# Performance work log

Measured on AMD Instinct MI355X. Metric: run time of the kernel, lower is better.

The kernel has to match this reference:

```python
import jax, jax.numpy as jnp
from jax import lax

D_MODEL = 1024
BATCH = 4
SEQ = 8192
DEPTH = 2

PLE_DIM = 256
NSA_HEADS = 8
NSA_HEAD_DIM = 64
NSA_GROUPS = 2
NSA_Q_PER_GROUP = NSA_HEADS // NSA_GROUPS
CMP_BLOCK = 32
CMP_STRIDE = 16
CMP_HIDDEN = 4 * NSA_HEAD_DIM
SLC_BLOCK = 64
N_SELECT = 16
WINDOW = 512
Q_BLOCK = 128
RET_HEADS = 4
RET_HEAD_DIM = 128
RET_CHUNK = 128
ROPE_BASE = 10000.0
D_FF = 4 * D_MODEL
EPS = 1e-6
MASK_VALUE = -1e30
FORCE_SCORE = 1e4

NSA_Q_W = NSA_HEADS * NSA_HEAD_DIM
NSA_KV_W = NSA_GROUPS * NSA_HEAD_DIM
NSA_GATE_W = 3 * NSA_HEADS
RET_W = RET_HEADS * RET_HEAD_DIM
IN_SPLITS = (NSA_Q_W, NSA_KV_W, NSA_KV_W, NSA_KV_W, NSA_KV_W, NSA_KV_W, NSA_KV_W, NSA_GATE_W,
             RET_W, RET_W, RET_W, RET_W, D_MODEL, D_MODEL)
D_IN = sum(IN_SPLITS)


def split_cols(z, sizes):
    out = []
    off = 0
    for s in sizes:
        out.append(z[..., off:off + s])
        off += s
    return out


def rmsnorm(x, g):
    xf = x.astype(jnp.float32)
    y = xf * lax.rsqrt(jnp.mean(xf * xf, axis=-1, keepdims=True) + EPS)
    return (y * g.astype(jnp.float32)).astype(x.dtype)


def rms_noaffine(x):
    xf = x.astype(jnp.float32)
    return xf * lax.rsqrt(jnp.mean(xf * xf, axis=-1, keepdims=True) + EPS)


def masked_softmax(s, mask):
    s = jnp.where(mask, s, MASK_VALUE)
    m = jnp.max(s, axis=-1, keepdims=True)
    e = jnp.exp(s - m) * mask
    return e / jnp.maximum(jnp.sum(e, axis=-1, keepdims=True), 1e-30)


def rope(x, pos):
    half = x.shape[-1] // 2
    inv = ROPE_BASE ** (-jnp.arange(half, dtype=jnp.float32) / half)
    ang = pos[:, None] * inv[None, :]
    cos = jnp.cos(ang)[:, None, :]
    sin = jnp.sin(ang)[:, None, :]
    x1 = x[..., :half].astype(jnp.float32)
    x2 = x[..., half:].astype(jnp.float32)
    return jnp.concatenate([x1 * cos - x2 * sin, x1 * sin + x2 * cos], axis=-1)


def nsa_mixer(q_in, kc_in, vc_in, ks_in, vs_in, kw_in, vw_in, gate_logits,
              qn_g, kn_g, pos_k, pos_v, w1_k, w2_k, w1_v, w2_v):
    B, S = q_in.shape[:2]
    G, Hg, dh = NSA_GROUPS, NSA_Q_PER_GROUP, NSA_HEAD_DIM
    dtype = q_in.dtype
    scale = dh ** -0.5
    q = rmsnorm(q_in.reshape(B, S, G, Hg, dh).transpose(0, 2, 3, 1, 4), qn_g)

    def kv_heads(z):
        return z.reshape(B, S, G, dh).transpose(0, 2, 1, 3)

    k_c, v_c = kv_heads(kc_in), kv_heads(vc_in)
    k_s, v_s = rmsnorm(kv_heads(ks_in), kn_g), kv_heads(vs_in)
    k_w, v_w = rmsnorm(kv_heads(kw_in), kn_g), kv_heads(vw_in)
    gates = jax.nn.sigmoid(gate_logits.astype(jnp.float32)).reshape(B, S, 3, G, Hg).transpose(0, 3, 4, 1, 2)

    nc = S // CMP_STRIDE
    starts = jnp.arange(nc) * CMP_STRIDE
    idx = jnp.minimum(starts[:, None] + jnp.arange(CMP_BLOCK)[None, :], S - 1)
    cmp_end = starts + CMP_BLOCK - 1

    def compress(z, pos, w1, w2):
        zb = (z[:, :, idx] + pos).reshape(B, G, nc, CMP_BLOCK * dh)
        return jax.nn.gelu(zb @ w1) @ w2

    k_cmp = rmsnorm(compress(k_c, pos_k, w1_k, w2_k), kn_g)
    v_cmp = compress(v_c, pos_v, w1_v, w2_v)

    ns = S // SLC_BLOCK
    n_sel = min(N_SELECT, ns)
    ratio = SLC_BLOCK // CMP_STRIDE
    k_blk = k_s.reshape(B, G, ns, SLC_BLOCK, dh)
    v_blk = v_s.reshape(B, G, ns, SLC_BLOCK, dh)
    b_ix = jnp.arange(B)[:, None, None, None]
    g_ix = jnp.arange(G)[None, :, None, None]

    pad = ((0, 0), (0, 0), (WINDOW, 0), (0, 0))
    k_w_pad = jnp.pad(k_w, pad)
    v_w_pad = jnp.pad(v_w, pad)

    def query_block(c):
        q0 = c * Q_BLOCK
        qc = lax.dynamic_slice_in_dim(q, q0, Q_BLOCK, axis=3)
        gc = lax.dynamic_slice_in_dim(gates, q0, Q_BLOCK, axis=3)
        t = q0 + jnp.arange(Q_BLOCK)

        s = jnp.einsum('bghqd,bgnd->bghqn', qc, k_cmp).astype(jnp.float32) * scale
        p_cmp = masked_softmax(s, cmp_end[None, :] <= t[:, None])
        o_cmp = jnp.einsum('bghqn,bgnd->bghqd', p_cmp.astype(dtype), v_cmp)

        imp = jnp.sum(p_cmp, axis=2).reshape(B, G, Q_BLOCK, ns, ratio)
        imp_blk = jnp.sum(imp, axis=-1) + jnp.pad(imp[..., :-1, -1], ((0, 0), (0, 0), (0, 0), (1, 0)))
        blk = jnp.arange(ns)[None, :]
        cur = (t // SLC_BLOCK)[:, None]
        forced = (blk == 0) | (blk == cur) | (blk == cur - 1)
        score = jnp.where(forced, FORCE_SCORE, imp_blk)
        score = jnp.where(blk > cur, MASK_VALUE, score)
        _, sel = lax.top_k(score, n_sel)
        ks = k_blk[b_ix, g_ix, sel]
        vs = v_blk[b_ix, g_ix, sel]
        kpos = sel[..., None] * SLC_BLOCK + jnp.arange(SLC_BLOCK)
        smask = (kpos <= t[:, None, None]).reshape(B, G, Q_BLOCK, n_sel * SLC_BLOCK)[:, :, None]
        s = jnp.einsum('bghqd,bgqnkd->bghqnk', qc, ks).astype(jnp.float32) * scale
        p_slc = masked_softmax(s.reshape(B, G, Hg, Q_BLOCK, n_sel * SLC_BLOCK), smask)
        o_slc = jnp.einsum('bghqnk,bgqnkd->bghqd',
                           p_slc.reshape(B, G, Hg, Q_BLOCK, n_sel, SLC_BLOCK).astype(dtype), vs)

        kw = lax.dynamic_slice_in_dim(k_w_pad, q0, Q_BLOCK + WINDOW, axis=2)
        vw = lax.dynamic_slice_in_dim(v_w_pad, q0, Q_BLOCK + WINDOW, axis=2)
        wpos = q0 - WINDOW + jnp.arange(Q_BLOCK + WINDOW)
        dist = t[:, None] - wpos[None, :]
        wmask = (dist >= 0) & (dist < WINDOW) & (wpos[None, :] >= 0)
        s = jnp.einsum('bghqd,bgkd->bghqk', qc, kw).astype(jnp.float32) * scale
        p_win = masked_softmax(s, wmask)
        o_win = jnp.einsum('bghqk,bgkd->bghqd', p_win.astype(dtype), vw)

        return gc[..., 0:1] * o_cmp + gc[..., 1:2] * o_slc + gc[..., 2:3] * o_win

    out = lax.map(query_block, jnp.arange(S // Q_BLOCK))
    return out.transpose(1, 0, 4, 2, 3, 5).reshape(B, S, NSA_Q_W).astype(dtype)


def retention(q_in, k_in, v_in, g_in):
    B, S = q_in.shape[:2]
    H, dk, C = RET_HEADS, RET_HEAD_DIM, RET_CHUNK
    dtype = q_in.dtype
    pos = jnp.arange(S, dtype=jnp.float32)
    q = rope(q_in.reshape(B, S, H, dk), pos)
    k = rope(k_in.reshape(B, S, H, dk), pos) * (dk ** -0.5)
    v = v_in.reshape(B, S, H, dk).astype(jnp.float32)
    nch = S // C

    def chunks(z):
        return z.reshape(B, nch, C, H, dk).transpose(0, 3, 1, 2, 4)

    qc, kc, vc = chunks(q), chunks(k), chunks(v)
    gamma = 1.0 - 2.0 ** (-5.0 - jnp.arange(H, dtype=jnp.float32))
    lg = jnp.log(gamma)
    n = jnp.arange(C, dtype=jnp.float32)
    diff = n[:, None] - n[None, :]
    decay = jnp.where(diff >= 0, jnp.exp(lg[:, None, None] * jnp.maximum(diff, 0.0)), 0.0)
    xi = jnp.exp(lg[:, None] * (n + 1.0))[None, :, None, :, None]
    zeta = jnp.exp(lg[:, None] * (C - 1.0 - n))[None, :, None, :, None]
    g_chunk = jnp.exp(lg * C)[None, :, None, None]

    inner = jnp.einsum('bhcnd,bhcmd->bhcnm', qc, kc) * decay[None, :, None]
    inner = jnp.einsum('bhcnm,bhcme->bhcne', inner, vc)
    kv = jnp.einsum('bhcmd,bhcme->cbhde', kc * zeta, vc)

    def step(R, kv_c):
        return g_chunk * R + kv_c, R

    _, R_prev = lax.scan(step, jnp.zeros((B, H, dk, dk), jnp.float32), kv)
    cross = jnp.einsum('bhcnd,cbhde->bhcne', qc * xi, R_prev)
    y = rms_noaffine(inner + cross)
    y = y.transpose(0, 2, 3, 1, 4).reshape(B, S, RET_W)
    return (jax.nn.silu(g_in.astype(jnp.float32)) * y).astype(dtype)


def setup_inputs(seed: int = 0) -> dict:
    key = jax.random.key(seed)
    ks = jax.random.split(key, 21)
    f32 = jnp.float32

    def nrm(k, shape, scale):
        return jax.random.normal(k, shape, f32) * scale

    def gain(k, shape):
        return 1.0 + 0.1 * jax.random.normal(k, shape, f32)

    dh = NSA_HEAD_DIM
    return {
        "x": nrm(ks[0], (BATCH, SEQ, D_MODEL), 1.0),
        "p": nrm(ks[1], (DEPTH, BATCH, SEQ, PLE_DIM), 1.0),
        "norm_mix": gain(ks[2], (DEPTH, D_MODEL)),
        "w_in": nrm(ks[3], (DEPTH, D_MODEL, D_IN), D_MODEL ** -0.5),
        "nsa_q_norm": gain(ks[4], (DEPTH, dh)),
        "nsa_k_norm": gain(ks[5], (DEPTH, dh)),
        "cmp_pos_k": nrm(ks[6], (DEPTH, CMP_BLOCK, dh), 0.1),
        "cmp_pos_v": nrm(ks[7], (DEPTH, CMP_BLOCK, dh), 0.1),
        "cmp_w1_k": nrm(ks[8], (DEPTH, CMP_BLOCK * dh, CMP_HIDDEN), (CMP_BLOCK * dh) ** -0.5),
        "cmp_w2_k": nrm(ks[9], (DEPTH, CMP_HIDDEN, dh), CMP_HIDDEN ** -0.5),
        "cmp_w1_v": nrm(ks[10], (DEPTH, CMP_BLOCK * dh, CMP_HIDDEN), (CMP_BLOCK * dh) ** -0.5),
        "cmp_w2_v": nrm(ks[11], (DEPTH, CMP_HIDDEN, dh), CMP_HIDDEN ** -0.5),
        "w_up_nsa": nrm(ks[12], (DEPTH, NSA_Q_W, D_MODEL), NSA_Q_W ** -0.5),
        "w_up_ret": nrm(ks[13], (DEPTH, RET_W, D_MODEL), RET_W ** -0.5),
        "w_out": nrm(ks[14], (DEPTH, D_MODEL, D_MODEL), D_MODEL ** -0.5),
        "norm_mlp": gain(ks[15], (DEPTH, D_MODEL)),
        "w_ff1": nrm(ks[16], (DEPTH, D_MODEL, D_FF), D_MODEL ** -0.5),
        "w_ff2": nrm(ks[17], (DEPTH, D_FF, D_MODEL), D_FF ** -0.5),
        "norm_ple": gain(ks[18], (DEPTH, D_MODEL)),
        "w_ple": nrm(ks[19], (DEPTH, PLE_DIM, D_MODEL), PLE_DIM ** -0.5),
        "w_ple_gate": nrm(ks[20], (DEPTH, D_MODEL, D_MODEL), D_MODEL ** -0.5),
    }


def reference(x, p, norm_mix, w_in, nsa_q_norm, nsa_k_norm, cmp_pos_k, cmp_pos_v,
              cmp_w1_k, cmp_w2_k, cmp_w1_v, cmp_w2_v, w_up_nsa, w_up_ret, w_out,
              norm_mlp, w_ff1, w_ff2, norm_ple, w_ple, w_ple_gate):
    for i in range(DEPTH):
        h = rmsnorm(x, norm_mix[i])
        z = h @ w_in[i]
        (q_a, kc, vc, ks_, vs_, kw, vw, g_nsa, rq, rk, rv, rg, merge_a, merge_b) = split_cols(z, IN_SPLITS)
        y_a = nsa_mixer(q_a, kc, vc, ks_, vs_, kw, vw, g_nsa, nsa_q_norm[i], nsa_k_norm[i],
                        cmp_pos_k[i], cmp_pos_v[i], cmp_w1_k[i], cmp_w2_k[i], cmp_w1_v[i], cmp_w2_v[i]) @ w_up_nsa[i]
        y_b = retention(rq, rk, rv, rg) @ w_up_ret[i]
        mix = jax.nn.sigmoid(merge_a) * y_a + jax.nn.sigmoid(merge_b) * y_b
        x = x + mix @ w_out[i]
        h = rmsnorm(x, norm_mlp[i])
        x = x + jnp.square(jax.nn.relu(h @ w_ff1[i])) @ w_ff2[i]
        gate = jax.nn.sigmoid(rmsnorm(x, norm_ple[i]) @ w_ple_gate[i])
        x = x + gate * (p[i] @ w_ple[i])
    return x
```

## Files before the change

### kernel.hip

```cpp
#include <hip/hip_runtime.h>
#include <hip/hip_cooperative_groups.h>
#include <cstdio>
#include <cstdint>
namespace cg = cooperative_groups;

typedef __attribute__((ext_vector_type(8))) short bf16x8;
typedef __attribute__((ext_vector_type(4))) float f32x4;
typedef unsigned short bf16_t;
typedef __attribute__((ext_vector_type(4))) unsigned u32x4;
#define DI __device__ __forceinline__

#define T_TOK 32768
#define SEQ 8192
#define DM 1024
#define ZS 5400
#define C_Q 0
#define C_KC 512
#define C_VC 640
#define C_KS 768
#define C_VS 896
#define C_KW 1024
#define C_VW 1152
#define C_GT 1280
#define C_RQ 1304
#define C_RK 1816
#define C_RV 2328
#define C_RG 2840
#define C_MA 3352
#define C_MB 4376
#define NPAD_IN 5504
#define TS 8256

#define W_IN 0
#define W_C1K 5636096
#define W_C1V 6160384
#define W_UPA 6684672
#define W_UPR 7208960
#define W_OUT 7733248
#define W_FF1 8781824
#define W_FF2 12976128
#define W_PLE 17170432
#define W_PG 17432576
#define W_LAYER 18481152

#define O_WT 0ull
#define O_ROPE 36962304ull
#define O_BIAS 41156608ull
#define O_HID 41160704ull
#define O_KCMP 45355008ull
#define O_VCMPT 45879296ull
#define O_VST 46403584ull
#define O_VWT 54857728ull
#define O_RVT 63311872ull
#define O_KZT 97128448ull
#define O_Z 130945024ull
#define O_ONSA 484839424ull
#define O_BAR 518393856ull
#define BAR_BYTES 13824
#define O_KVD 518407680ull
#define O_RP 535184896ull
#define WS_NEED 536233472ull
#define DYN_LDS 131072

struct Params {
  const float* x; const float* p; const float* norm_mix; const float* w_in;
  const float* nsa_q_norm; const float* nsa_k_norm; const float* cmp_pos_k; const float* cmp_pos_v;
  const float* cmp_w1_k; const float* cmp_w2_k; const float* cmp_w1_v; const float* cmp_w2_v;
  const float* w_up_nsa; const float* w_up_ret; const float* w_out; const float* norm_mlp;
  const float* w_ff1; const float* w_ff2; const float* norm_ple; const float* w_ple; const float* w_ple_gate;
  float* out; char* ws;
};

DI unsigned pack2(float a, float b) {
  typedef __attribute__((ext_vector_type(2))) __bf16 bf2;
  typedef __attribute__((ext_vector_type(2))) float f2;
  f2 v = {a, b};
  bf2 r = __builtin_convertvector(v, bf2);
  return __builtin_bit_cast(unsigned, r);
}
DI bf16_t f2bf(float a) { return (bf16_t)(pack2(a, 0.f) & 0xffffu); }
DI float bf2f(bf16_t h) { return __uint_as_float(((unsigned)h) << 16); }
DI float bflo(unsigned u) { return __uint_as_float(u << 16); }
DI float bfhi(unsigned u) { return __uint_as_float(u & 0xffff0000u); }
DI float shx(float v, int mask, int lane) {
  return __int_as_float(__builtin_amdgcn_ds_bpermute((lane ^ mask) << 2, __float_as_int(v)));
}
DI uint32_t shxu(uint32_t v, int mask, int lane) {
  return (uint32_t)__builtin_amdgcn_ds_bpermute((lane ^ mask) << 2, (int)v);
}
DI float shfrom(float v, int srclane) {
  return __int_as_float(__builtin_amdgcn_ds_bpermute(srclane << 2, __float_as_int(v)));
}
DI float wave_sum(float v, int lane) {
#pragma unroll
  for (int o = 32; o > 0; o >>= 1) v += shx(v, o, lane);
  return v;
}
DI int TID() { int t = threadIdx.x & 255; asm volatile("" : "+v"(t)); return t; }
DI int HALF() { return __builtin_amdgcn_readfirstlane((int)(threadIdx.x >> 8)); }
#define VBID ((int)(blockIdx.x * 2) + HALF())
#define NVB ((int)(gridDim.x * 2))
DI float sigmoidf(float x) { return 1.f / (1.f + __expf(-x)); }
DI f32x4 mfma16(bf16x8 a, bf16x8 b, f32x4 c) { return __builtin_amdgcn_mfma_f32_16x16x32_bf16(a, b, c, 0, 0, 0); }
DI bf16x8 mk8(unsigned a, unsigned b, unsigned c, unsigned d) {
  uint4 u = make_uint4(a, b, c, d);
  return __builtin_bit_cast(bf16x8, u);
}

template <class AP, class BP>
DI void g_load(u32x4 (&ra)[4], u32x4 (&rb)[4], const AP& ap, const BP& bp, int kb, int lrow, int lch) {
#pragma unroll
  for (int i = 0; i < 4; ++i) {
    ra[i] = *(const u32x4*)(ap(lrow + 32 * i, kb) + lch * 8);
    rb[i] = *(const u32x4*)(bp(lrow + 32 * i, kb) + lch * 8);
  }
}
DI void g_store(bf16_t* As, bf16_t* Bs, const u32x4 (&ra)[4], const u32x4 (&rb)[4], int buf, int lrow, int lch) {
#pragma unroll
  for (int i = 0; i < 4; ++i) {
    int r = lrow + 32 * i;
    int off = buf * 8192 + r * 64 + ((lch ^ ((r >> 1) & 7)) << 3);
    *(u32x4*)(As + off) = ra[i];
    *(u32x4*)(Bs + off) = rb[i];
  }
}
DI void g_compute(f32x4 (&acc)[4][4], const bf16_t* a, const bf16_t* b, int wm, int wn, int lane) {
  bf16x8 af[2][4], bfr[2][4];
#pragma unroll
  for (int ks = 0; ks < 2; ++ks)
#pragma unroll
    for (int i = 0; i < 4; ++i) {
      int r = wm * 64 + i * 16 + (lane & 15);
      af[ks][i] = *(const bf16x8*)(a + r * 64 + (((ks * 4 + (lane >> 4)) ^ ((r >> 1) & 7)) << 3));
      int r2 = wn * 64 + i * 16 + (lane & 15);
      bfr[ks][i] = *(const bf16x8*)(b + r2 * 64 + (((ks * 4 + (lane >> 4)) ^ ((r2 >> 1) & 7)) << 3));
    }
  __builtin_amdgcn_s_setprio(1);
#pragma unroll
  for (int ks = 0; ks < 2; ++ks)
#pragma unroll
    for (int i = 0; i < 4; ++i)
#pragma unroll
      for (int j = 0; j < 4; ++j) acc[i][j] = mfma16(bfr[ks][j], af[ks][i], acc[i][j]);
  __builtin_amdgcn_s_setprio(0);
}
template <class AP, class BP>
DI void gemm_accum(f32x4 (&acc)[4][4], AP ap, BP bp, int nkb, bf16_t* lds) {
  const int tid = TID(), lane = tid & 63, w = tid >> 6;
  const int wm = w >> 1, wn = w & 1;
  const int lrow = tid >> 3, lch = tid & 7;
  bf16_t* As = lds;
  bf16_t* Bs = lds + 16384;
  u32x4 ra0[4], rb0[4], ra1[4], rb1[4];
  __syncthreads();
  g_load(ra0, rb0, ap, bp, 0, lrow, lch);
  g_load(ra1, rb1, ap, bp, 1, lrow, lch);
  g_store(As, Bs, ra0, rb0, 0, lrow, lch);
  __syncthreads();
  for (int kb = 0; kb < nkb; kb += 2) {
    const int k2 = (kb + 2 < nkb) ? kb + 2 : nkb - 2;
    g_load(ra0, rb0, ap, bp, k2, lrow, lch);
    __builtin_amdgcn_sched_barrier(0);
    g_compute(acc, As, Bs, wm, wn, lane);
    g_store(As, Bs, ra1, rb1, 1, lrow, lch);
    __syncthreads();
    g_load(ra1, rb1, ap, bp, k2 + 1, lrow, lch);
    __builtin_amdgcn_sched_barrier(0);
    g_compute(acc, As + 8192, Bs + 8192, wm, wn, lane);
    g_store(As, Bs, ra0, rb0, 0, lrow, lch);
    __syncthreads();
  }
}
template <class E>
DI void gemm_epi(f32x4 (&acc)[4][4], int m0, int n0, E e) {
  const int tid_ = TID();
  const int lane = tid_ & 63, w = tid_ >> 6;
  const int wm = w >> 1, wn = w & 1;
#pragma unroll
  for (int i = 0; i < 4; ++i)
#pragma unroll
    for (int j = 0; j < 4; ++j) {
      int m = m0 + wm * 64 + i * 16 + (lane & 15);
      int n = n0 + wn * 64 + j * 16 + (lane >> 4) * 4;
      e(m, n, acc[i][j]);
    }
}
template <class F>
DI void gemm_epi_staged(f32x4 (&acc)[4][4], int m0, int n0, bf16_t* lds, F f, bf16_t* dst, size_t ld, int nmax) {
  const int tid_ = TID();
  const int lane = tid_ & 63, w = tid_ >> 6;
  const int wm = w >> 1, wn = w & 1;
#pragma unroll
  for (int i = 0; i < 4; ++i)
#pragma unroll
    for (int j = 0; j < 4; ++j) {
      const int ml = wm * 64 + i * 16 + (lane & 15);
      const int nl = wn * 64 + j * 16 + (lane >> 4) * 4;
      f32x4 a = acc[i][j];
      f(m0 + ml, n0 + nl, a);
      uint2 u;
      u.x = pack2(a[0], a[1]);
      u.y = pack2(a[2], a[3]);
      *(uint2*)(lds + ml * 136 + nl) = u;
    }
  __syncthreads();
#pragma unroll
  for (int it = 0; it < 8; ++it) {
    const int idx = tid_ + 256 * it;
    const int row = idx >> 4, ch = idx & 15;
    const u32x4 v = *(const u32x4*)(lds + row * 136 + ch * 8);
    const int n = n0 + ch * 8;
    if (n < nmax) *(u32x4*)(dst + (size_t)(m0 + row) * ld + n) = v;
  }
}
DI void gemm_epi_resid(f32x4 (&acc)[4][4], int m0, int n0, int ntile, bf16_t* lds, const float* xin, float* out, bf16_t* xb, float* rowpart) {
// ... 789 lines not shown
DI void load128(int tid, bf16_t* lds, const bf16_t* base, size_t stride) {
  u32x4 r[8];
#pragma unroll
  for (int i = 0; i < 8; ++i) {
    int idx = tid + 256 * i;
    int row = idx >> 4, ch = idx & 15;
    r[i] = *(const u32x4*)(base + (size_t)row * stride + ch * 8);
  }
#pragma unroll
  for (int i = 0; i < 8; ++i) {
    int idx = tid + 256 * i;
    int row = idx >> 4, ch = idx & 15;
    *(u32x4*)(lds + row * 128 + ((ch ^ (row & 15)) << 3)) = r[i];
  }
}

DI void ret_tile(const Params& p, int b, int h, int c, bf16_t* lds) {
  const int tid = TID(), lane = tid & 63, w = tid >> 6, quad = lane >> 4, col = lane & 15;
  const float lg2 = log2f(1.f - exp2f(-5.f - (float)h));
  bf16_t* z = (bf16_t*)(p.ws + O_Z);
  const bf16_t* rvT = (const bf16_t*)(p.ws + O_RVT);
  bf16_t* zc = z + ((size_t)(b * SEQ + c * 128)) * ZS;
  bf16x8 qf[2][4];
#pragma unroll
  for (int nt = 0; nt < 2; ++nt)
#pragma unroll
    for (int ks = 0; ks < 4; ++ks) {
      int n = 32 * w + nt * 16 + col;
      qf[nt][ks] = *(const bf16x8*)(zc + (size_t)n * ZS + C_RQ + h * 128 + ks * 32 + quad * 8);
    }
  f32x4 acc[8][2];
#pragma unroll
  for (int et = 0; et < 8; ++et)
#pragma unroll
    for (int nt = 0; nt < 2; ++nt) acc[et][nt] = f32x4{0.f, 0.f, 0.f, 0.f};
  __syncthreads();
  load128(tid, lds, zc + C_RV + h * 128, ZS);
  __syncthreads();
#pragma unroll
  for (int ks = 0; ks < 4; ++ks)
#pragma unroll
    for (int et = 0; et < 8; ++et) {
      int row = et * 16 + col;
      bf16x8 af = *(const bf16x8*)(lds + row * 128 + (((ks * 4 + quad) ^ (row & 15)) << 3));
#pragma unroll
      for (int nt = 0; nt < 2; ++nt) acc[et][nt] = mfma16(af, qf[nt][ks], acc[et][nt]);
    }
#pragma unroll
  for (int nt = 0; nt < 2; ++nt) {
    int n = 32 * w + nt * 16 + col;
    float xi = exp2f(lg2 * (float)(n + 1));
#pragma unroll
    for (int et = 0; et < 8; ++et) acc[et][nt] *= xi;
  }
  __syncthreads();
  load128(tid, lds, zc + C_RK + h * 128, ZS);
  __syncthreads();
  bf16x8 pf[2][4];
#pragma unroll
  for (int nt = 0; nt < 2; ++nt) {
    f32x4 s[8];
#pragma unroll
    for (int mt = 0; mt < 8; ++mt) s[mt] = f32x4{0.f, 0.f, 0.f, 0.f};
#pragma unroll
    for (int ks = 0; ks < 4; ++ks)
#pragma unroll
      for (int mt = 0; mt < 8; ++mt) {
        if (mt <= 2 * w + 1) {
          int row = mt * 16 + col;
          bf16x8 af = *(const bf16x8*)(lds + row * 128 + (((ks * 4 + quad) ^ (row & 15)) << 3));
          s[mt] = mfma16(af, qf[nt][ks], s[mt]);
        }
      }
    const int n = 32 * w + nt * 16 + col;
#pragma unroll
    for (int c2 = 0; c2 < 4; ++c2) {
      float v[8];
#pragma unroll
      for (int i = 0; i < 8; ++i) {
        const int mt = 2 * c2 + (i >> 2), j = i & 3;
        const int m = mt * 16 + quad * 4 + j;
        v[i] = (n >= m) ? s[mt][j] * exp2f(lg2 * (float)(n - m)) : 0.f;
      }
      pf[nt][c2] = mk8(pack2(v[0], v[1]), pack2(v[2], v[3]), pack2(v[4], v[5]), pack2(v[6], v[7]));
    }
  }
  __syncthreads();
  load128(tid, lds, rvT + ((size_t)((b * 4 + h) * 128)) * TS + c * 128, TS);
  __syncthreads();
#pragma unroll
  for (int c2 = 0; c2 < 4; ++c2) {
    if (2 * c2 <= 2 * w + 1) {
#pragma unroll
      for (int et = 0; et < 8; ++et) {
        int row = et * 16 + col;
        int sw = row & 15;
        uint2 a = *(const uint2*)(lds + row * 128 + (((4 * c2 + (quad >> 1)) ^ sw) << 3) + (quad & 1) * 4);
        uint2 bb = *(const uint2*)(lds + row * 128 + (((4 * c2 + 2 + (quad >> 1)) ^ sw) << 3) + (quad & 1) * 4);
        bf16x8 vf = mk8(a.x, a.y, bb.x, bb.y);
#pragma unroll
        for (int nt = 0; nt < 2; ++nt) acc[et][nt] = mfma16(vf, pf[nt][c2], acc[et][nt]);
      }
    }
  }
#pragma unroll
  for (int nt = 0; nt < 2; ++nt) {
    float ss = 0.f;
#pragma unroll
    for (int et = 0; et < 8; ++et)
#pragma unroll
      for (int j = 0; j < 4; ++j) ss += acc[et][nt][j] * acc[et][nt][j];
    ss += shx(ss, 16, lane);
    ss += shx(ss, 32, lane);
    const float rs = rsqrtf(ss * (1.f / 128.f) + 1e-6f);
    const int n = 32 * w + nt * 16 + col;
    bf16_t* zr = zc + (size_t)n * ZS;
#pragma unroll
    for (int et = 0; et < 8; ++et) {
      const int e0 = et * 16 + quad * 4;
      uint2 gv = *(const uint2*)(zr + C_RG + h * 128 + e0);
      float g0 = bflo(gv.x), g1 = bfhi(gv.x), g2 = bflo(gv.y), g3 = bfhi(gv.y);
      uint2 o;
      o.x = pack2(acc[et][nt][0] * rs * g0 * sigmoidf(g0), acc[et][nt][1] * rs * g1 * sigmoidf(g1));
      o.y = pack2(acc[et][nt][2] * rs * g2 * sigmoidf(g2), acc[et][nt][3] * rs * g3 * sigmoidf(g3));
      *(uint2*)(zr + C_RQ + h * 128 + e0) = o;
    }
  }
}

#define GEMM_TILE_LOOP(NT)                                                             \
  for (int qp_ = (int)(blockIdx.x >> 3), per_ = (int)(gridDim.x >> 3), xcd_ = (int)(blockIdx.x & 7), q_ = 0, mt = 0, ntile = 0; \
       2 * qp_ < 32 * (NT) && ((q_ = 2 * qp_ + HALF()), (mt = (((xcd_ + 8 * (q_ / (8 * (NT)))) << 3) + ((q_ % (8 * (NT))) & 7)), ntile = ((q_ % (8 * (NT))) >> 3)), true); \
       qp_ += per_)


DI int TID8() { int t = threadIdx.x; asm volatile("" : "+v"(t)); return t; }
DI void g8_load(u32x4 (&ra)[4], u32x4 (&rb)[4], const bf16_t* a, size_t lda, const bf16_t* b, size_t ldb, int kb, int lrow, int lch) {
#pragma unroll
  for (int i = 0; i < 4; ++i) {
    ra[i] = *(const u32x4*)(a + (size_t)(lrow + 64 * i) * lda + kb * 64 + lch * 8);
    rb[i] = *(const u32x4*)(b + (size_t)(lrow + 64 * i) * ldb + kb * 64 + lch * 8);
  }
}
DI void g8_store(bf16_t* S, const u32x4 (&ra)[4], const u32x4 (&rb)[4], int lrow, int lch) {
#pragma unroll
  for (int i = 0; i < 4; ++i) {
    const int r = lrow + 64 * i;
    const int off = r * 64 + ((lch ^ ((r >> 1) & 7)) << 3);
    *(u32x4*)(S + off) = ra[i];
    *(u32x4*)(S + 16384 + off) = rb[i];
  }
}
DI void g8_load1(u32x4 (&r4)[4], const bf16_t* a, size_t lda, int kb, int lrow, int lch) {
#pragma unroll
  for (int i = 0; i < 4; ++i) r4[i] = *(const u32x4*)(a + (size_t)(lrow + 64 * i) * lda + kb * 64 + lch * 8);
}
DI void g8_store1(bf16_t* S, const u32x4 (&r4)[4], int lrow, int lch) {
#pragma unroll
  for (int i = 0; i < 4; ++i) {
    const int r = lrow + 64 * i;
    *(u32x4*)(S + r * 64 + ((lch ^ ((r >> 1) & 7)) << 3)) = r4[i];
  }
}
template <int KS0 = 0, int KS1 = 2>
DI void g8_compute(f32x4 (&acc)[8][4], const bf16_t* S, int wm, int wn, int lane) {
#pragma unroll
  for (int ks = KS0; ks < KS1; ++ks) {
    bf16x8 af[8], bfr[4];
#pragma unroll
    for (int i = 0; i < 8; ++i) {
      const int r = wm * 128 + i * 16 + (lane & 15);
      af[i] = *(const bf16x8*)(S + r * 64 + (((ks * 4 + (lane >> 4)) ^ ((r >> 1) & 7)) << 3));
    }
#pragma unroll
    for (int j = 0; j < 4; ++j) {
      const int r = wn * 64 + j * 16 + (lane & 15);
      bfr[j] = *(const bf16x8*)(S + 16384 + r * 64 + (((ks * 4 + (lane >> 4)) ^ ((r >> 1) & 7)) << 3));
    }
    __builtin_amdgcn_s_setprio(1);
#pragma unroll
    for (int i = 0; i < 8; ++i)
#pragma unroll
      for (int j = 0; j < 4; ++j) acc[i][j] = mfma16(bfr[j], af[i], acc[i][j]);
    __builtin_amdgcn_s_setprio(0);
  }
}
DI void gemm8_accum(f32x4 (&acc)[8][4], const bf16_t* a, size_t lda, const bf16_t* b, size_t ldb, int nkb, bf16_t* L) {
  const int tid = TID8(), lane = tid & 63, w = tid >> 6;
  const int wm = w >> 2, wn = w & 3;
  const int lrow = tid >> 3, lch = tid & 7;
  u32x4 ra[4], rb[4];
  g8_load(ra, rb, a, lda, b, ldb, 0, lrow, lch);
  __syncthreads();
  g8_store(L, ra, rb, lrow, lch);
  g8_load(ra, rb, a, lda, b, ldb, 1, lrow, lch);
  for (int kb = 0; kb + 1 < nkb; ++kb) {
    __syncthreads();
    const int k2 = (kb + 2 < nkb) ? kb + 2 : kb + 1;
    g8_store1(L + ((kb + 1) & 1) * 32768, ra, lrow, lch);
    g8_load1(ra, a, lda, k2, lrow, lch);
    __builtin_amdgcn_sched_barrier(0);
    g8_compute<0, 1>(acc, L + (kb & 1) * 32768, wm, wn, lane);
    __builtin_amdgcn_sched_barrier(0);
    g8_store1(L + ((kb + 1) & 1) * 32768 + 16384, rb, lrow, lch);
    g8_load1(rb, b, ldb, k2, lrow, lch);
    __builtin_amdgcn_sched_barrier(0);
    g8_compute<1, 2>(acc, L + (kb & 1) * 32768, wm, wn, lane);
  }
  __syncthreads();
  g8_compute(acc, L + ((nkb - 1) & 1) * 32768, wm, wn, lane);
  __syncthreads();
}
DI void zero_acc8(f32x4 (&acc)[8][4]) {
#pragma unroll
  for (int i = 0; i < 8; ++i)
#pragma unroll
    for (int j = 0; j < 4; ++j) acc[i][j] = f32x4{0.f, 0.f, 0.f, 0.f};
}
template <class F>
DI void gemm8_epi_staged(f32x4 (&acc)[8][4], int m0, int n0, bf16_t* L, F f, bf16_t* dst, size_t ld, int nmax) {
  const int tid = TID8(), lane = tid & 63, w = tid >> 6;
  const int wm = w >> 2, wn = w & 3;
#pragma unroll
  for (int half = 0; half < 2; ++half) {
    if (wm == half) {
#pragma unroll
      for (int i = 0; i < 8; ++i)
#pragma unroll
        for (int j = 0; j < 4; ++j) {
          const int ml = i * 16 + (lane & 15);
          const int nl = wn * 64 + j * 16 + (lane >> 4) * 4;
          f32x4 a = acc[i][j];
          f(m0 + half * 128 + ml, n0 + nl, a);
          uint2 u;
          u.x = pack2(a[0], a[1]);
          u.y = pack2(a[2], a[3]);
          *(uint2*)(L + ml * 264 + nl) = u;
        }
    }
    __syncthreads();
#pragma unroll
    for (int it = 0; it < 8; ++it) {
      const int idx = tid + 512 * it;
      const int row = idx >> 5, ch = idx & 31;
      const u32x4 v = *(const u32x4*)(L + row * 264 + ch * 8);
      const int n = n0 + ch * 8;
      if (n < nmax) *(u32x4*)(dst + (size_t)(m0 + half * 128 + row) * ld + n) = v;
    }
    __syncthreads();
  }
}
DI void gemm8_epi_resid(f32x4 (&acc)[8][4], int m0, int n0, int ntile8, bf16_t* L, const float* xin, float* out, bf16_t* xb, float* rowpart) {
  const int tid = TID8(), lane = tid & 63, w = tid >> 6;
  const int wm = w >> 2, wn = w & 3;
  float* red = (float*)L;
#pragma unroll
  for (int i = 0; i < 8; ++i) {
    const int ml = wm * 128 + i * 16 + (lane & 15);
    const size_t rowoff = (size_t)(m0 + ml) * DM;
    float ss = 0.f;
#pragma unroll
    for (int j = 0; j < 4; ++j) {
      const int n = n0 + wn * 64 + j * 16 + (lane >> 4) * 4;
      const float4 xv = *(const float4*)(xin + rowoff + n);
      const float o0 = xv.x + acc[i][j][0], o1 = xv.y + acc[i][j][1], o2 = xv.z + acc[i][j][2], o3 = xv.w + acc[i][j][3];
      *(float4*)(out + rowoff + n) = make_float4(o0, o1, o2, o3);
      ss += o0 * o0 + o1 * o1 + o2 * o2 + o3 * o3;
      uint2 u;
      u.x = pack2(o0, o1);
      u.y = pack2(o2, o3);
      *(uint2*)(xb + rowoff + n) = u;
    }
    ss += shx(ss, 16, lane);
    ss += shx(ss, 32, lane);
    if ((lane >> 4) == 0) red[wn * 256 + ml] = ss;
  }
  __syncthreads();
  {
    const int row = tid & 255, h = tid >> 8;
    rowpart[(size_t)(ntile8 * 2 + h) * T_TOK + m0 + row] = red[(2 * h) * 256 + row] + red[(2 * h + 1) * 256 + row];
  }
}
template <class E>
DI void gemm8_epi(f32x4 (&acc)[8][4], int m0, int n0, E e) {
  const int tid = TID8(), lane = tid & 63, w = tid >> 6;
  const int wm = w >> 2, wn = w & 3;
#pragma unroll
  for (int i = 0; i < 8; ++i)
#pragma unroll
    for (int j = 0; j < 4; ++j) {
      const int m = m0 + wm * 128 + i * 16 + (lane & 15);
      const int n = n0 + wn * 64 + j * 16 + (lane >> 4) * 4;
      e(m, n, acc[i][j]);
    }
}
DI void row_rs8(float (&rsv)[8], const float* rowpart, int m0) {
  const int tid = TID8(), lane = tid & 63, wm = tid >> 8;
#pragma unroll
  for (int i = 0; i < 8; ++i) {
    const int m = m0 + wm * 128 + i * 16 + (lane & 15);
    float s = 0.f;
#pragma unroll
    for (int t = 0; t < 8; ++t) s += rowpart[(size_t)t * T_TOK + m];
    rsv[i] = rsqrtf(s * (1.f / 1024.f) + 1e-6f);
  }
}
DI void scale_rows8(f32x4 (&acc)[8][4], const float (&rsv)[8]) {
#pragma unroll
  for (int i = 0; i < 8; ++i)
#pragma unroll
    for (int j = 0; j < 4; ++j) acc[i][j] *= rsv[i];
}
#define GEMM8_TILE_LOOP(NT8)                                                            \
  for (int q_ = (int)(blockIdx.x >> 3), per_ = (int)(gridDim.x >> 3), xcd_ = (int)(blockIdx.x & 7), mt = 0, ntile = 0; \
       q_ < 16 * (NT8) && ((mt = (((xcd_ + 8 * (q_ / (4 * (NT8)))) << 2) + ((q_ % (4 * (NT8))) & 3)), ntile = ((q_ % (4 * (NT8))) >> 2)), true); \
       q_ += per_)

#define XB_TMO      128
#define XB_XCNT(j)  (256  + 64 * (j))
#define XB_XSUB(j)  (1280 + 64 * (j))
#define XB_XGEN(j)  (2304 + 64 * (j))
#define XB_TOP      3328
#define XB_TOPGEN   3392
#define XB_SPIN_CAP (1u << 20)
DI unsigned xb_ld(unsigned* p) { return __hip_atomic_load(p, __ATOMIC_RELAXED, __HIP_MEMORY_SCOPE_AGENT); }
DI unsigned xb_add(unsigned* p, unsigned v) { return __hip_atomic_fetch_add(p, v, __ATOMIC_RELAXED, __HIP_MEMORY_SCOPE_AGENT); }
DI unsigned xb_xcc_id() { return (unsigned)__builtin_amdgcn_s_getreg((3 << 11) | 20) & 0xFu; }
#define XB_SPIN(cond, bar) do { unsigned _sp = 0; while (cond) { __builtin_amdgcn_s_sleep(1); \
    if ((++_sp & 255u) == 0u) { if (xb_ld(&(bar)[XB_TMO])) break; if (_sp > XB_SPIN_CAP) { atomicAdd(&(bar)[XB_TMO], 1u); break; } } } } while (0)

DI void xcd_barrier(unsigned* bar, const unsigned x, const unsigned nloc, const unsigned nx) {
  asm volatile("s_waitcnt vmcnt(0)" ::: "memory");
  __syncthreads();
  if (threadIdx.x == 0) {
    __builtin_amdgcn_s_waitcnt(0);
    const unsigned old = xb_add(&bar[XB_XSUB(x)], 1u);
    const unsigned gen = old / nloc;
    if (old + 1u == (gen + 1u) * nloc) {
      __builtin_amdgcn_fence(__ATOMIC_RELEASE, "agent");
      asm volatile("s_waitcnt vmcnt(0)" ::: "memory");
      const unsigned og = xb_add(&bar[XB_TOP], 1u);
      const unsigned tg = og / nx;
      if (og + 1u == (tg + 1u) * nx) xb_add(&bar[XB_TOPGEN], 1u);
      else XB_SPIN(xb_ld(&bar[XB_TOPGEN]) == tg, bar);
      __builtin_amdgcn_fence(__ATOMIC_ACQUIRE, "agent");
      xb_add(&bar[XB_XGEN(x)], 1u);
      asm volatile("s_waitcnt vmcnt(0)" ::: "memory");
    } else {
      XB_SPIN(xb_ld(&bar[XB_XGEN(x)]) == gen, bar);
      __builtin_amdgcn_fence(__ATOMIC_ACQUIRE, "agent");
      asm volatile("s_waitcnt vmcnt(0)" ::: "memory");
    }
  }
  __syncthreads();
}

__global__ void __launch_bounds__(512, 2) mega(Params p) {
  extern __shared__ __attribute__((aligned(16))) bf16_t lds_all[];
  bf16_t* lds = lds_all + HALF() * 32768;
  cg::grid_group grid = cg::this_grid();
  const int nb = NVB;
  bf16_t* wt = (bf16_t*)(p.ws + O_WT);
  bf16_t* z = (bf16_t*)(p.ws + O_Z);
  bf16_t* hbuf = (bf16_t*)(p.ws + O_VST);
  bf16_t* ubuf = z;
  bf16_t* p16 = (bf16_t*)(p.ws + O_KVD);
  float* rowpart = (float*)(p.ws + O_RP);
  bf16_t* hid = (bf16_t*)(p.ws + O_HID);
  const float* bias = (const float*)(p.ws + O_BIAS);

  unsigned* bar = (unsigned*)(p.ws + O_BAR);
  const unsigned xb_x = xb_xcc_id();
  if (threadIdx.x == 0) (void)xb_add(&bar[XB_XCNT(xb_x)], 1u);
  unsigned xb_nloc = 1u, xb_nx = 1u;

  for (int layer = 0; layer < 2; ++layer) {
    const bf16_t* wl = wt;
    const float* xin = (layer == 0) ? p.x : p.out;

    phase0(p, layer);
    norm_phase(xin, p.norm_mix + layer * DM, hbuf);
    if (layer == 0) {
      grid.sync();
      unsigned mine = 0u, cnt = 0u;
#pragma unroll
      for (unsigned j = 0; j < 16; ++j) {
        const unsigned c = xb_ld(&bar[XB_XCNT(j)]);
        cnt += (c > 0u) ? 1u : 0u;
        mine = (j == xb_x) ? c : mine;
      }
      xb_nloc = __builtin_amdgcn_readfirstlane(mine > 0u ? mine : 1u);
      xb_nx = __builtin_amdgcn_readfirstlane(cnt > 0u ? cnt : 1u);
    } else {
      xcd_barrier(bar, xb_x, xb_nloc, xb_nx);
    }

    GEMM8_TILE_LOOP(22) {
      const int m0 = mt * 256, n0 = ntile * 256;
      f32x4 acc8[8][4];
      zero_acc8(acc8);
      gemm8_accum(acc8, hbuf + (size_t)m0 * DM, DM, wl + W_IN + (size_t)n0 * 1024, 1024, 16, lds_all);
      gemm8_epi_staged(acc8, m0, n0, lds_all, [&](int, int, f32x4&) {}, z, ZS, ZS);
    }
    xcd_barrier(bar, xb_x, xb_nloc, xb_nx);

    post_z(p, layer);
    xcd_barrier(bar, xb_x, xb_nloc, xb_nx);

    for (int u_ = (int)blockIdx.x, t = 0; (u_ < 64 || u_ - 64 < 512) && ((t = (u_ < 64) ? 2 * u_ + HALF() : 128 + 2 * (u_ - 64) + HALF()), true); u_ = (u_ < 64) ? 1 << 20 : u_ + (int)gridDim.x - 64) {
      f32x4 acc[4][4];
      zero_acc(acc);
      if (t < 128) {
        const int kv = t >> 6, mt = (t >> 1) & 31, ntile = t & 1;
        const int m0 = mt * 128, n0 = ntile * 128;
        const bf16_t* kvd = (const bf16_t*)(p.ws + O_KVD) + (size_t)kv * 8 * SEQ * 64;
        auto ap = [&](int r, int kb) -> const bf16_t* {
          int row = m0 + r;
          int bg = row >> 9, c = row & 511;
          int tk = 16 * c + kb;
          tk = tk > (SEQ - 1) ? (SEQ - 1) : tk;
          return kvd + ((size_t)(bg * SEQ + tk)) * 64;
        };
        gemm_accum(acc, ap, RowPtr{wl + (kv ? W_C1V : W_C1K) + (size_t)n0 * 2048, 2048}, 32, lds);
        const float* bs = bias + kv * 256;
        bf16_t* hd = hid + (size_t)kv * 4096 * 256;
        gemm_epi(acc, m0, n0, [&](int m, int n, f32x4& a) {
          float o[4];
#pragma unroll
          for (int j = 0; j < 4; ++j) {
            float xv = a[j] + bs[n + j];
            float y = 0.7978845608028654f * (xv + 0.044715f * xv * xv * xv);
            float th = 1.f - 2.f / (__expf(2.f * y) + 1.f);
            o[j] = 0.5f * xv * (1.f + th);
          }
          uint2 u;
          u.x = pack2(o[0], o[1]);
          u.y = pack2(o[2], o[3]);
          *(uint2*)(hd + (size_t)m * 256 + n) = u;
        });
      } else {
        const int idx = t - 128;
        const int c = idx & 63, bh = idx >> 6;
        const bf16_t* rvT = (const bf16_t*)(p.ws + O_RVT) + ((size_t)bh * 128) * TS + c * 128;
        const bf16_t* kzT = (const bf16_t*)(p.ws + O_KZT) + ((size_t)bh * 128) * TS + c * 128;
        gemm_accum(acc, RowPtr{rvT, TS}, RowPtr{kzT, TS}, 2, lds);
        bf16_t* dst = z + ((size_t)((bh >> 2) * SEQ + c * 128)) * ZS + C_RV + (bh & 3) * 128;
        gemm_epi_staged(acc, 0, 0, lds, [&](int, int, f32x4&) {}, dst, ZS, 128);
      }
    }
    xcd_barrier(bar, xb_x, xb_nloc, xb_nx);

    phase4b(p, layer);
    {
      const float* pl = p.p + (size_t)layer * T_TOK * 256;
      const int gtid = VBID * 256 + TID();
      const int gthreads = nb * 256;
      for (int i = gtid; i < T_TOK * 32; i += gthreads) {
        float4 a = ((const float4*)pl)[2 * i], b2 = ((const float4*)pl)[2 * i + 1];
        ((uint4*)p16)[i] = make_uint4(pack2(a.x, a.y), pack2(a.z, a.w), pack2(b2.x, b2.y), pack2(b2.z, b2.w));
      }
    }
    xcd_barrier(bar, xb_x, xb_nloc, xb_nx);

    float nsa_c;
    {
      const int ln = TID() & 63;
      float gq = fabsf(p.nsa_q_norm[layer * 64 + ln]), gk = fabsf(p.nsa_k_norm[layer * 64 + ln]);
#pragma unroll
      for (int o = 32; o > 0; o >>= 1) {
        gq = fmaxf(gq, shx(gq, o, ln));
        gk = fmaxf(gk, shx(gk, o, ln));
      }
      nsa_c = 8.f * gq * gk;
    }
    const bool nsa_fx = nsa_c < 30.f;
    const float nsa_cl = nsa_c * 1.4426950408889634f;
    for (int t = VBID; t < 2048; t += nb) {
      if (t < 1024) {
        const int tile = (t < 512) ? 127 - (t >> 3) : ((t - 512) >> 3), bg = t & 7;
        if (nsa_fx) nsa_tile<true>(p, bg >> 1, bg & 1, tile, lds, nsa_cl);
        else nsa_tile<false>(p, bg >> 1, bg & 1, tile, lds, 0.f);
      } else {
        const int idx = t - 1024;
        ret_tile(p, idx >> 8, (idx >> 6) & 3, idx & 63, lds);
      }
    }
    xcd_barrier(bar, xb_x, xb_nloc, xb_nx);

    GEMM8_TILE_LOOP(4) {
      const int m0 = mt * 256, n0 = ntile * 256;
      f32x4 acc8[8][4];
      zero_acc8(acc8);
      gemm8_accum(acc8, (const bf16_t*)(p.ws + O_ONSA) + (size_t)m0 * 512, 512, wl + W_UPA + (size_t)n0 * 512, 512, 8, lds_all);
      gemm8_epi(acc8, m0, n0, [&](int m, int n, f32x4& a) {
        uint2 ua = *(const uint2*)(z + (size_t)m * ZS + C_MA + n);
        uint2 ub = *(const uint2*)(z + (size_t)m * ZS + C_MB + n);
        a[0] *= sigmoidf(bflo(ua.x)) / sigmoidf(bflo(ub.x));
        a[1] *= sigmoidf(bfhi(ua.x)) / sigmoidf(bfhi(ub.x));
        a[2] *= sigmoidf(bflo(ua.y)) / sigmoidf(bflo(ub.y));
        a[3] *= sigmoidf(bfhi(ua.y)) / sigmoidf(bfhi(ub.y));
      });
      gemm8_accum(acc8, z + (size_t)m0 * ZS + C_RQ, ZS, wl + W_UPR + (size_t)n0 * 512, 512, 8, lds_all);
      gemm8_epi_staged(acc8, m0, n0, lds_all, [&](int m, int n, f32x4& a) {
        uint2 ub = *(const uint2*)(z + (size_t)m * ZS + C_MB + n);
        a[0] *= sigmoidf(bflo(ub.x)); a[1] *= sigmoidf(bfhi(ub.x));
        a[2] *= sigmoidf(bflo(ub.y)); a[3] *= sigmoidf(bfhi(ub.y));
      }, z + C_RK, ZS, 1024);
    }
    xcd_barrier(bar, xb_x, xb_nloc, xb_nx);

    GEMM8_TILE_LOOP(4) {
      const int m0 = mt * 256, n0 = ntile * 256;
      f32x4 acc8[8][4];
      zero_acc8(acc8);
      gemm8_accum(acc8, z + (size_t)m0 * ZS + C_RK, ZS, wl + W_OUT + (size_t)n0 * 1024, 1024, 16, lds_all);
      gemm8_epi_resid(acc8, m0, n0, ntile, lds_all, xin, p.out, hbuf, rowpart);
    }
    xcd_barrier(bar, xb_x, xb_nloc, xb_nx);

    GEMM8_TILE_LOOP(16) {
      const int m0 = mt * 256, n0 = ntile * 256;
      f32x4 acc8[8][4];
      zero_acc8(acc8);
      float rsv[8];
      row_rs8(rsv, rowpart, m0);
      gemm8_accum(acc8, hbuf + (size_t)m0 * DM, DM, wl + W_FF1 + (size_t)n0 * 1024, 1024, 16, lds_all);
      scale_rows8(acc8, rsv);
      gemm8_epi_staged(acc8, m0, n0, lds_all, [&](int, int, f32x4& a) {
        float r0 = fmaxf(a[0], 0.f), r1 = fmaxf(a[1], 0.f), r2 = fmaxf(a[2], 0.f), r3 = fmaxf(a[3], 0.f);
        a[0] = r0 * r0; a[1] = r1 * r1; a[2] = r2 * r2; a[3] = r3 * r3;
      }, ubuf, 4096, 4096);
    }
    xcd_barrier(bar, xb_x, xb_nloc, xb_nx);

    GEMM8_TILE_LOOP(4) {
      const int m0 = mt * 256, n0 = ntile * 256;
      f32x4 acc8[8][4];
      zero_acc8(acc8);
      gemm8_accum(acc8, ubuf + (size_t)m0 * 4096, 4096, wl + W_FF2 + (size_t)n0 * 4096, 4096, 64, lds_all);
      gemm8_epi_resid(acc8, m0, n0, ntile, lds_all, p.out, p.out, hbuf, rowpart);
    }
    xcd_barrier(bar, xb_x, xb_nloc, xb_nx);

    GEMM8_TILE_LOOP(4) {
      const int m0 = mt * 256, n0 = ntile * 256;
      f32x4 acc8[8][4];
      zero_acc8(acc8);
      gemm8_accum(acc8, p16 + (size_t)m0 * 256, 256, wl + W_PLE + (size_t)n0 * 256, 256, 4, lds_all);
      bf16_t* ppb = z + (size_t)T_TOK * 256;
      gemm8_epi_staged(acc8, m0, n0, lds_all, [&](int, int, f32x4&) {}, ppb, DM, 1024);
      zero_acc8(acc8);
      float rsv[8];
      row_rs8(rsv, rowpart, m0);
      gemm8_accum(acc8, hbuf + (size_t)m0 * DM, DM, wl + W_PG + (size_t)n0 * 1024, 1024, 16, lds_all);
      scale_rows8(acc8, rsv);
      gemm8_epi(acc8, m0, n0, [&](int m, int n, f32x4& a) {
        uint2 pv = *(const uint2*)(ppb + (size_t)m * DM + n);
        float4* o = (float4*)(p.out + (size_t)m * DM + n);
        float4 xv = *o;
        *o = make_float4(xv.x + sigmoidf(a[0]) * bflo(pv.x), xv.y + sigmoidf(a[1]) * bfhi(pv.x),
                         xv.z + sigmoidf(a[2]) * bflo(pv.y), xv.w + sigmoidf(a[3]) * bfhi(pv.y));
      });
    }
    xcd_barrier(bar, xb_x, xb_nloc, xb_nx);
  }
}

extern "C" void kernel_launch(void* const* d_in, const int* in_sizes, int n_in,
                              void* d_out, int out_size, void* d_ws, size_t ws_size,
                              hipStream_t stream) {
  static int grid_blocks = 0;
  if (!grid_blocks) {
    int dev = 0, cus = 0, per_cu = 0;
    hipGetDevice(&dev);
    hipDeviceGetAttribute(&cus, hipDeviceAttributeMultiprocessorCount, dev);
    hipFuncSetAttribute((const void*)mega, hipFuncAttributeMaxDynamicSharedMemorySize, DYN_LDS);
    hipOccupancyMaxActiveBlocksPerMultiprocessor(&per_cu, mega, 512, DYN_LDS);
    if (per_cu > 1) per_cu = 1;
    if (per_cu < 1) per_cu = 1;
    grid_blocks = cus * per_cu;
  }
  if (ws_size < WS_NEED) {
    fprintf(stderr, "workspace too small: %zu < %llu\n", ws_size, (unsigned long long)WS_NEED);
    return;
  }
  Params p{};
  p.x = (const float*)d_in[0]; p.p = (const float*)d_in[1]; p.norm_mix = (const float*)d_in[2]; p.w_in = (const float*)d_in[3];
  p.nsa_q_norm = (const float*)d_in[4]; p.nsa_k_norm = (const float*)d_in[5]; p.cmp_pos_k = (const float*)d_in[6];
  p.cmp_pos_v = (const float*)d_in[7]; p.cmp_w1_k = (const float*)d_in[8]; p.cmp_w2_k = (const float*)d_in[9];
  p.cmp_w1_v = (const float*)d_in[10]; p.cmp_w2_v = (const float*)d_in[11]; p.w_up_nsa = (const float*)d_in[12];
  p.w_up_ret = (const float*)d_in[13]; p.w_out = (const float*)d_in[14]; p.norm_mlp = (const float*)d_in[15];
  p.w_ff1 = (const float*)d_in[16]; p.w_ff2 = (const float*)d_in[17]; p.norm_ple = (const float*)d_in[18];
  p.w_ple = (const float*)d_in[19]; p.w_ple_gate = (const float*)d_in[20];
  p.out = (float*)d_out; p.ws = (char*)d_ws;
  hipMemsetAsync((char*)d_ws + O_BAR, 0, BAR_BYTES, stream);
  void* args[] = {&p};
  hipError_t e = hipLaunchCooperativeKernel((void*)mega, dim3(grid_blocks), dim3(512), args, DYN_LDS, stream);
  if (e != hipSuccess) fprintf(stderr, "cooperative launch failed: %s (grid %d)\n", hipGetErrorString(e), grid_blocks);
}
```

Measured before the change: 5.305 ms.

## Prefetch next GEMM tile's first k-block during current tile's tail and epilogue

The bf16 GEMM mainloop now loads the first k-block of the next tile (or of the next chained GEMM) during the last iterations of the current one and stores it into the LDS buffer, so the following call can skip its prologue load when `pre` is set. The epilogue staging and reduction scratch move to an offset LDS region, and dynamic LDS grows, so the prefetched tile is not overwritten. Global address arithmetic also switches to precomputed 32-bit offsets. This aims to hide the pipeline fill latency across tile boundaries, at the cost of extra LDS and subtle buffer-lifetime correctness risks, and relies on every `nkb` being at least 2.

After: 5.252 ms. Within noise of the previous version (-1.0%).

```diff
diff --git a/kernel.hip b/kernel.hip
--- a/kernel.hip
+++ b/kernel.hip
@@ -60,7 +60,7 @@
 #define O_KVD 518407680ull
 #define O_RP 535184896ull
 #define WS_NEED 536233472ull
-#define DYN_LDS 131072
+#define DYN_LDS 139264
 
 struct Params {
   const float* x; const float* p; const float* norm_mix; const float* w_in;
@@ -1156,8 +1156,13 @@
   }
 }
 DI void g8_load1(u32x4 (&r4)[4], const bf16_t* a, size_t lda, int kb, int lrow, int lch) {
-#pragma unroll
-  for (int i = 0; i < 4; ++i) r4[i] = *(const u32x4*)(a + (size_t)(lrow + 64 * i) * lda + kb * 64 + lch * 8);
+  const bf16_t* base = a + kb * 64;
+  const unsigned ld32 = (unsigned)lda;
+#pragma unroll
+  for (int i = 0; i < 4; ++i) {
+    const unsigned off = (unsigned)(lrow + 64 * i) * ld32 + (unsigned)(lch * 8);
+    r4[i] = *(const u32x4*)(base + off);
+  }
 }
 DI void g8_store1(bf16_t* S, const u32x4 (&r4)[4], int lrow, int lch) {
 #pragma unroll
@@ -1189,31 +1194,61 @@
     __builtin_amdgcn_s_setprio(0);
   }
 }
-DI void gemm8_accum(f32x4 (&acc)[8][4], const bf16_t* a, size_t lda, const bf16_t* b, size_t ldb, int nkb, bf16_t* L) {
+DI void g8_load1o(u32x4 (&r4)[4], const bf16_t* base, const unsigned (&off)[4]) {
+#pragma unroll
+  for (int i = 0; i < 4; ++i) r4[i] = *(const u32x4*)(base + off[i]);
+}
+DI void gemm8_accum(f32x4 (&acc)[8][4], const bf16_t* a, size_t lda, const bf16_t* b, size_t ldb, int nkb, bf16_t* L,
+                    const bool pre, const bf16_t* an, size_t ldan, const bf16_t* bn, size_t ldbn) {
   const int tid = TID8(), lane = tid & 63, w = tid >> 6;
   const int wm = w >> 2, wn = w & 3;
   const int lrow = tid >> 3, lch = tid & 7;
   u32x4 ra[4], rb[4];
-  g8_load(ra, rb, a, lda, b, ldb, 0, lrow, lch);
-  __syncthreads();
-  g8_store(L, ra, rb, lrow, lch);
-  g8_load(ra, rb, a, lda, b, ldb, 1, lrow, lch);
-  for (int kb = 0; kb + 1 < nkb; ++kb) {
+  unsigned offa[4], offb[4];
+#pragma unroll
+  for (int i = 0; i < 4; ++i) {
+    offa[i] = (unsigned)(lrow + 64 * i) * (unsigned)lda + (unsigned)(lch * 8);
+    offb[i] = (unsigned)(lrow + 64 * i) * (unsigned)ldb + (unsigned)(lch * 8);
+  }
+  if (!pre) {
+    g8_load1o(ra, a, offa);
+    g8_load1o(rb, b, offb);
     __syncthreads();
-    const int k2 = (kb + 2 < nkb) ? kb + 2 : kb + 1;
+    g8_store(L, ra, rb, lrow, lch);
+  }
+  g8_load1o(ra, a + 64, offa);
+  g8_load1o(rb, b + 64, offb);
+  for (int kb = 0; kb + 2 < nkb; ++kb) {
+    __syncthreads();
     g8_store1(L + ((kb + 1) & 1) * 32768, ra, lrow, lch);
-    g8_load1(ra, a, lda, k2, lrow, lch);
+    g8_load1o(ra, a + (kb + 2) * 64, offa);
     __builtin_amdgcn_sched_barrier(0);
     g8_compute<0, 1>(acc, L + (kb & 1) * 32768, wm, wn, lane);
     __builtin_amdgcn_sched_barrier(0);
     g8_store1(L + ((kb + 1) & 1) * 32768 + 16384, rb, lrow, lch);
-    g8_load1(rb, b, ldb, k2, lrow, lch);
+    g8_load1o(rb, b + (kb + 2) * 64, offb);
     __builtin_amdgcn_sched_barrier(0);
     g8_compute<1, 2>(acc, L + (kb & 1) * 32768, wm, wn, lane);
   }
   __syncthreads();
-  g8_compute(acc, L + ((nkb - 1) & 1) * 32768, wm, wn, lane);
+  g8_store1(L + 32768, ra, lrow, lch);
+  g8_load1(ra, an, ldan, 0, lrow, lch);
+  __builtin_amdgcn_sched_barrier(0);
+  g8_compute<0, 1>(acc, L, wm, wn, lane);
+  __builtin_amdgcn_sched_barrier(0);
+  g8_store1(L + 32768 + 16384, rb, lrow, lch);
+  g8_load1(rb, bn, ldbn, 0, lrow, lch);
+  __builtin_amdgcn_sched_barrier(0);
+  g8_compute<1, 2>(acc, L, wm, wn, lane);
   __syncthreads();
+  g8_store1(L, ra, lrow, lch);
+  __builtin_amdgcn_sched_barrier(0);
+  g8_compute<0, 1>(acc, L + 32768, wm, wn, lane);
+  __builtin_amdgcn_sched_barrier(0);
+  g8_store1(L + 16384, rb, lrow, lch);
+  __builtin_amdgcn_sched_barrier(0);
+  g8_compute<1, 2>(acc, L + 32768, wm, wn, lane);
+  __syncthreads();
 }
 DI void zero_acc8(f32x4 (&acc)[8][4]) {
 #pragma unroll
@@ -1222,7 +1257,8 @@
     for (int j = 0; j < 4; ++j) acc[i][j] = f32x4{0.f, 0.f, 0.f, 0.f};
 }
 template <class F>
-DI void gemm8_epi_staged(f32x4 (&acc)[8][4], int m0, int n0, bf16_t* L, F f, bf16_t* dst, size_t ld, int nmax) {
+DI void gemm8_epi_staged(f32x4 (&acc)[8][4], int m0, int n0, bf16_t* L0, F f, bf16_t* dst, size_t ld, int nmax) {
+  bf16_t* L = L0 + 32768;
   const int tid = TID8(), lane = tid & 63, w = tid >> 6;
   const int wm = w >> 2, wn = w & 3;
 #pragma unroll
@@ -1257,7 +1293,7 @@
 DI void gemm8_epi_resid(f32x4 (&acc)[8][4], int m0, int n0, int ntile8, bf16_t* L, const float* xin, float* out, bf16_t* xb, float* rowpart) {
   const int tid = TID8(), lane = tid & 63, w = tid >> 6;
   const int wm = w >> 2, wn = w & 3;
-  float* red = (float*)L;
+  float* red = (float*)(L + 32768);
 #pragma unroll
   for (int i = 0; i < 8; ++i) {
     const int ml = wm * 128 + i * 16 + (lane & 15);
@@ -1315,10 +1351,12 @@
 #pragma unroll
     for (int j = 0; j < 4; ++j) acc[i][j] *= rsv[i];
 }
+#define G8_TILE(q, NT8, MT, NTL) \
+  MT = (((xcd_ + 8 * ((q) / (4 * (NT8)))) << 2) + (((q) % (4 * (NT8))) & 3)); NTL = (((q) % (4 * (NT8))) >> 2);
 #define GEMM8_TILE_LOOP(NT8)                                                            \
-  for (int q_ = (int)(blockIdx.x >> 3), per_ = (int)(gridDim.x >> 3), xcd_ = (int)(blockIdx.x & 7), mt = 0, ntile = 0; \
-       q_ < 16 * (NT8) && ((mt = (((xcd_ + 8 * (q_ / (4 * (NT8)))) << 2) + ((q_ % (4 * (NT8))) & 3)), ntile = ((q_ % (4 * (NT8))) >> 2)), true); \
-       q_ += per_)
+  for (int q_ = (int)(blockIdx.x >> 3), per_ = (int)(gridDim.x >> 3), xcd_ = (int)(blockIdx.x & 7), first_ = 1, mt = 0, ntile = 0, mtn = 0, ntilen = 0; \
+       q_ < 16 * (NT8) && ([&] { G8_TILE(q_, NT8, mt, ntile) const int qn_ = (q_ + per_ < 16 * (NT8)) ? q_ + per_ : q_; G8_TILE(qn_, NT8, mtn, ntilen) }(), true); \
+       q_ += per_, first_ = 0)
 
 #define XB_TMO      128
 #define XB_XCNT(j)  (256  + 64 * (j))
@@ -1403,7 +1441,8 @@
       const int m0 = mt * 256, n0 = ntile * 256;
       f32x4 acc8[8][4];
       zero_acc8(acc8);
-      gemm8_accum(acc8, hbuf + (size_t)m0 * DM, DM, wl + W_IN + (size_t)n0 * 1024, 1024, 16, lds_all);
+      gemm8_accum(acc8, hbuf + (size_t)m0 * DM, DM, wl + W_IN + (size_t)n0 * 1024, 1024, 16, lds_all, !first_,
+                  hbuf + (size_t)mtn * 256 * DM, DM, wl + W_IN + (size_t)ntilen * 256 * 1024, 1024);
       gemm8_epi_staged(acc8, m0, n0, lds_all, [&](int, int, f32x4&) {}, z, ZS, ZS);
     }
     xcd_barrier(bar, xb_x, xb_nloc, xb_nx);
@@ -1495,7 +1534,8 @@
       const int m0 = mt * 256, n0 = ntile * 256;
       f32x4 acc8[8][4];
       zero_acc8(acc8);
-      gemm8_accum(acc8, (const bf16_t*)(p.ws + O_ONSA) + (size_t)m0 * 512, 512, wl + W_UPA + (size_t)n0 * 512, 512, 8, lds_all);
+      gemm8_accum(acc8, (const bf16_t*)(p.ws + O_ONSA) + (size_t)m0 * 512, 512, wl + W_UPA + (size_t)n0 * 512, 512, 8, lds_all, !first_,
+                  z + (size_t)m0 * ZS + C_RQ, ZS, wl + W_UPR + (size_t)n0 * 512, 512);
       gemm8_epi(acc8, m0, n0, [&](int m, int n, f32x4& a) {
         uint2 ua = *(const uint2*)(z + (size_t)m * ZS + C_MA + n);
         uint2 ub = *(const uint2*)(z + (size_t)m * ZS + C_MB + n);
@@ -1504,7 +1544,8 @@
         a[2] *= sigmoidf(bflo(ua.y)) / sigmoidf(bflo(ub.y));
         a[3] *= sigmoidf(bfhi(ua.y)) / sigmoidf(bfhi(ub.y));
       });
-      gemm8_accum(acc8, z + (size_t)m0 * ZS + C_RQ, ZS, wl + W_UPR + (size_t)n0 * 512, 512, 8, lds_all);
+      gemm8_accum(acc8, z + (size_t)m0 * ZS + C_RQ, ZS, wl + W_UPR + (size_t)n0 * 512, 512, 8, lds_all, true,
+                  (const bf16_t*)(p.ws + O_ONSA) + (size_t)mtn * 256 * 512, 512, wl + W_UPA + (size_t)ntilen * 256 * 512, 512);
       gemm8_epi_staged(acc8, m0, n0, lds_all, [&](int m, int n, f32x4& a) {
         uint2 ub = *(const uint2*)(z + (size_t)m * ZS + C_MB + n);
         a[0] *= sigmoidf(bflo(ub.x)); a[1] *= sigmoidf(bfhi(ub.x));
@@ -1517,7 +1558,8 @@
       const int m0 = mt * 256, n0 = ntile * 256;
       f32x4 acc8[8][4];
       zero_acc8(acc8);
-      gemm8_accum(acc8, z + (size_t)m0 * ZS + C_RK, ZS, wl + W_OUT + (size_t)n0 * 1024, 1024, 16, lds_all);
+      gemm8_accum(acc8, z + (size_t)m0 * ZS + C_RK, ZS, wl + W_OUT + (size_t)n0 * 1024, 1024, 16, lds_all, !first_,
+                  z + (size_t)mtn * 256 * ZS + C_RK, ZS, wl + W_OUT + (size_t)ntilen * 256 * 1024, 1024);
       gemm8_epi_resid(acc8, m0, n0, ntile, lds_all, xin, p.out, hbuf, rowpart);
     }
     xcd_barrier(bar, xb_x, xb_nloc, xb_nx);
@@ -1526,9 +1568,10 @@
       const int m0 = mt * 256, n0 = ntile * 256;
       f32x4 acc8[8][4];
       zero_acc8(acc8);
+      gemm8_accum(acc8, hbuf + (size_t)m0 * DM, DM, wl + W_FF1 + (size_t)n0 * 1024, 1024, 16, lds_all, !first_,
+                  hbuf + (size_t)mtn * 256 * DM, DM, wl + W_FF1 + (size_t)ntilen * 256 * 1024, 1024);
       float rsv[8];
       row_rs8(rsv, rowpart, m0);
-      gemm8_accum(acc8, hbuf + (size_t)m0 * DM, DM, wl + W_FF1 + (size_t)n0 * 1024, 1024, 16, lds_all);
       scale_rows8(acc8, rsv);
       gemm8_epi_staged(acc8, m0, n0, lds_all, [&](int, int, f32x4& a) {
         float r0 = fmaxf(a[0], 0.f), r1 = fmaxf(a[1], 0.f), r2 = fmaxf(a[2], 0.f), r3 = fmaxf(a[3], 0.f);
@@ -1541,7 +1584,8 @@
       const int m0 = mt * 256, n0 = ntile * 256;
       f32x4 acc8[8][4];
       zero_acc8(acc8);
-      gemm8_accum(acc8, ubuf + (size_t)m0 * 4096, 4096, wl + W_FF2 + (size_t)n0 * 4096, 4096, 64, lds_all);
+      gemm8_accum(acc8, ubuf + (size_t)m0 * 4096, 4096, wl + W_FF2 + (size_t)n0 * 4096, 4096, 64, lds_all, !first_,
+                  ubuf + (size_t)mtn * 256 * 4096, 4096, wl + W_FF2 + (size_t)ntilen * 256 * 4096, 4096);
       gemm8_epi_resid(acc8, m0, n0, ntile, lds_all, p.out, p.out, hbuf, rowpart);
     }
     xcd_barrier(bar, xb_x, xb_nloc, xb_nx);
@@ -1550,13 +1594,15 @@
       const int m0 = mt * 256, n0 = ntile * 256;
       f32x4 acc8[8][4];
       zero_acc8(acc8);
-      gemm8_accum(acc8, p16 + (size_t)m0 * 256, 256, wl + W_PLE + (size_t)n0 * 256, 256, 4, lds_all);
+      gemm8_accum(acc8, p16 + (size_t)m0 * 256, 256, wl + W_PLE + (size_t)n0 * 256, 256, 4, lds_all, !first_,
+                  hbuf + (size_t)m0 * DM, DM, wl + W_PG + (size_t)n0 * 1024, 1024);
       bf16_t* ppb = z + (size_t)T_TOK * 256;
       gemm8_epi_staged(acc8, m0, n0, lds_all, [&](int, int, f32x4&) {}, ppb, DM, 1024);
       zero_acc8(acc8);
+      gemm8_accum(acc8, hbuf + (size_t)m0 * DM, DM, wl + W_PG + (size_t)n0 * 1024, 1024, 16, lds_all, true,
+                  p16 + (size_t)mtn * 256 * 256, 256, wl + W_PLE + (size_t)ntilen * 256 * 256, 256);
       float rsv[8];
       row_rs8(rsv, rowpart, m0);
-      gemm8_accum(acc8, hbuf + (size_t)m0 * DM, DM, wl + W_PG + (size_t)n0 * 1024, 1024, 16, lds_all);
       scale_rows8(acc8, rsv);
       gemm8_epi(acc8, m0, n0, [&](int m, int n, f32x4& a) {
         uint2 pv = *(const uint2*)(ppb + (size_t)m * DM + n);
```
